# Performance work log

Measured on AMD Instinct MI355X. Metric: run time of the kernel, lower is better.

## Reference

```python
import jax, jax.numpy as jnp
from jax import lax
import numpy as np

D_MODEL = 1024
BATCH = 1
SEQ = 16384
DEPTH = 4

HEAD_DIM = 64
ROPE_THETA = 10000.0
LN_EPS = 1e-5
NEG_INF = -1e30
Q_BLOCK = 128

NSA_HEADS = 8
NSA_GROUPS = 2
NSA_HPG = NSA_HEADS // NSA_GROUPS
NSA_Q_W = NSA_HEADS * HEAD_DIM
NSA_KV_W = NSA_GROUPS * HEAD_DIM
CMP_LEN = 32
CMP_STRIDE = 16
CMP_HIDDEN = 128
SLC_BLOCK = 64
SLC_RATIO = SLC_BLOCK // CMP_STRIDE
SLC_TOPK = 16
NSA_WINDOW = 512
FORCE_SCORE = 1e6

DIL_PAIRS = ((128, 1), (512, 4), (2048, 16))
DIL_HPG = 4
DIL_HEADS = DIL_HPG * 3
DIL_W = DIL_HEADS * HEAD_DIM
DIL_OUT_W = DIL_HPG * HEAD_DIM

SGU_CHUNK = 128
SGU_GROUPS = 4
SGU_GROUP_CH = 128
SGU_WIDTH = SGU_GROUPS * SGU_GROUP_CH

FFN_DIM = 2816

N_BRANCH = 3
IN_COLS = NSA_Q_W + 6 * NSA_KV_W + N_BRANCH * NSA_HEADS + 3 * DIL_W + 2 * SGU_WIDTH + N_BRANCH * D_MODEL

DEEPNORM_ALPHA = (2 * DEPTH) ** 0.25
DEEPNORM_BETA = (8 * DEPTH) ** -0.25


def layer_norm(x, g, b):
    xf = x.astype(jnp.float32)
    mu = jnp.mean(xf, axis=-1, keepdims=True)
    var = jnp.mean(jnp.square(xf - mu), axis=-1, keepdims=True)
    return ((xf - mu) * lax.rsqrt(var + LN_EPS) * g + b).astype(x.dtype)


def swiglu(x, w_gate, w_up, w_down):
    return (jax.nn.silu(x @ w_gate) * (x @ w_up)) @ w_down


def rope_tables(seq):
    inv = 1.0 / (ROPE_THETA ** (jnp.arange(0, HEAD_DIM, 2, dtype=jnp.float32) / HEAD_DIM))
    ang = jnp.arange(seq, dtype=jnp.float32)[:, None] * inv[None, :]
    return jnp.cos(ang), jnp.sin(ang)


def apply_rope(x, cos, sin):
    half = HEAD_DIM // 2
    shape = (1, x.shape[1]) + (1,) * (x.ndim - 3) + (half,)
    c = cos.reshape(shape).astype(x.dtype)
    s = sin.reshape(shape).astype(x.dtype)
    x1, x2 = x[..., :half], x[..., half:]
    return jnp.concatenate([x1 * c - x2 * s, x2 * c + x1 * s], axis=-1)


def masked_softmax(scores, mask):
    s = jnp.where(mask, scores.astype(jnp.float32), NEG_INF)
    m = jnp.max(s, axis=-1, keepdims=True)
    e = jnp.exp(s - m) * mask
    den = jnp.sum(e, axis=-1, keepdims=True)
    p = e / jnp.maximum(den, 1e-30)
    lse = m[..., 0] + jnp.log(jnp.maximum(den[..., 0], 1e-30))
    return p, lse


def compress_blocks(x, pos, w1, w2):
    B, S, G, Dh = x.shape
    n_cmp = S // CMP_STRIDE
    xp = jnp.pad(x, ((0, 0), (0, CMP_STRIDE), (0, 0), (0, 0)))
    sub = xp.reshape(B, n_cmp + 1, CMP_STRIDE, G, Dh)
    blk = jnp.concatenate([sub[:, :-1], sub[:, 1:]], axis=2) + pos[None, None, :, None, :]
    flat = blk.transpose(0, 1, 3, 2, 4).reshape(B, n_cmp, G, CMP_LEN * Dh)
    return jax.nn.gelu(flat @ w1) @ w2


def nsa_mixer(q, k_c, v_c, k_s, v_s, k_w, v_w, gate, pk_pos, pk_w1, pk_w2, pv_pos, pv_w1, pv_w2, cos, sin):
    B, S = q.shape[:2]
    G, HPG, Dh = NSA_GROUPS, NSA_HPG, HEAD_DIM
    scale = Dh ** -0.5
    n_cmp = S // CMP_STRIDE
    n_slc = S // SLC_BLOCK
    n_blk = S // Q_BLOCK
    top_k = min(SLC_TOPK, n_slc)
    q = q.reshape(B, S, G, HPG, Dh)
    q_rot = apply_rope(q, cos, sin)
    k_s = apply_rope(k_s, cos, sin)
    k_w = apply_rope(k_w, cos, sin)
    kc = compress_blocks(k_c, pk_pos, pk_w1, pk_w2)
    vc = compress_blocks(v_c, pv_pos, pv_w1, pv_w2)
    c_end = jnp.arange(n_cmp) * CMP_STRIDE + (CMP_LEN - 1)
    ks_b = k_s.reshape(B, n_slc, SLC_BLOCK, G, Dh).transpose(0, 3, 1, 2, 4)
    vs_b = v_s.reshape(B, n_slc, SLC_BLOCK, G, Dh).transpose(0, 3, 1, 2, 4)
    kw_p = jnp.pad(k_w, ((0, 0), (NSA_WINDOW, 0), (0, 0), (0, 0)))
    vw_p = jnp.pad(v_w, ((0, 0), (NSA_WINDOW, 0), (0, 0), (0, 0)))
    slc_idx = jnp.arange(n_slc)
    bi = jnp.arange(B)[:, None, None, None]
    gi = jnp.arange(G)[None, :, None, None]

    def block_fn(args):
        blk, qr, qp = args
        t = blk * Q_BLOCK + jnp.arange(Q_BLOCK)
        s_c = jnp.einsum('bqghd,bngd->bghqn', qr, kc) * scale
        p_c, _ = masked_softmax(s_c, c_end[None, :] <= t[:, None])
        o_c = jnp.einsum('bghqn,bngd->bqghd', p_c.astype(vc.dtype), vc)
        imp = jnp.pad(jnp.sum(p_c, axis=2), ((0, 0), (0, 0), (0, 0), (1, SLC_RATIO - 1)))
        p_slc = imp[..., :n_cmp].reshape(B, G, Q_BLOCK, n_slc, SLC_RATIO).sum(-1) + imp[..., SLC_RATIO::SLC_RATIO]
        cur = (t // SLC_BLOCK)[:, None]
        forced = (slc_idx[None] == 0) | (slc_idx[None] == cur) | (slc_idx[None] == cur - 1)
        future = slc_idx[None] * SLC_BLOCK > t[:, None]
        sel_score = jnp.where(forced, FORCE_SCORE, jnp.where(future, -1.0, p_slc))
        _, idx = lax.top_k(sel_score, top_k)
        kg = ks_b[bi, gi, idx].reshape(B, G, Q_BLOCK, top_k * SLC_BLOCK, Dh)
        vg = vs_b[bi, gi, idx].reshape(B, G, Q_BLOCK, top_k * SLC_BLOCK, Dh)
        kpos = (idx[..., None] * SLC_BLOCK + jnp.arange(SLC_BLOCK)).reshape(B, G, Q_BLOCK, top_k * SLC_BLOCK)
        s_s = jnp.einsum('bqghd,bgqkd->bghqk', qp, kg) * scale
        p_s, _ = masked_softmax(s_s, (kpos <= t[None, None, :, None])[:, :, None])
        o_s = jnp.einsum('bghqk,bgqkd->bqghd', p_s.astype(vg.dtype), vg)
        kw = lax.dynamic_slice_in_dim(kw_p, blk * Q_BLOCK, Q_BLOCK + NSA_WINDOW, axis=1)
        vw = lax.dynamic_slice_in_dim(vw_p, blk * Q_BLOCK, Q_BLOCK + NSA_WINDOW, axis=1)
        kpos_w = blk * Q_BLOCK - NSA_WINDOW + jnp.arange(Q_BLOCK + NSA_WINDOW)
        diff = t[:, None] - kpos_w[None, :]
        m_w = (diff >= 0) & (diff < NSA_WINDOW) & (kpos_w[None, :] >= 0)
        s_w = jnp.einsum('bqghd,bkgd->bghqk', qp, kw) * scale
        p_w, _ = masked_softmax(s_w, m_w)
        o_w = jnp.einsum('bghqk,bkgd->bqghd', p_w.astype(vw.dtype), vw)
        return o_c, o_s, o_w

    def to_blocks(x):
        return jnp.moveaxis(x.reshape(B, n_blk, Q_BLOCK, G, HPG, Dh), 1, 0)

    o_c, o_s, o_w = lax.map(block_fn, (jnp.arange(n_blk), to_blocks(q), to_blocks(q_rot)))
    back = lambda o: jnp.moveaxis(o, 0, 1).reshape(B, S, G, HPG, Dh)
    g = jax.nn.sigmoid(gate.reshape(B, S, G, HPG, N_BRANCH))[..., None]
    o = g[..., 0, :] * back(o_c) + g[..., 1, :] * back(o_s) + g[..., 2, :] * back(o_w)
    return o.reshape(B, S, NSA_Q_W)


def dilated_group(q, k, v, span, dil):
    B, S, Hg, Dh = q.shape
    unit = dil * Q_BLOCK
    s_pad = -(-S // unit) * unit
    m_len = s_pad // dil
    n_sub = m_len // Q_BLOCK

    def to_sub(x):
        x = jnp.pad(x, ((0, 0), (0, s_pad - S), (0, 0), (0, 0)))
        x = x.reshape(B, m_len, dil, Hg, Dh).transpose(0, 2, 1, 3, 4)
        return x.reshape(B, dil, n_sub, Q_BLOCK, Hg, Dh)

    def with_prev(x):
        prev = jnp.pad(x, ((0, 0), (0, 0), (1, 0), (0, 0), (0, 0), (0, 0)))[:, :, :-1]
        return jnp.concatenate([prev, x], axis=3)

    qs = to_sub(q)
    ks = with_prev(to_sub(k))
    vs = with_prev(to_sub(v))
    scores = jnp.einsum('brnqhd,brnkhd->brnhqk', qs, ks) * (Dh ** -0.5)
    qi = jnp.arange(Q_BLOCK)[:, None] + Q_BLOCK
    ki = jnp.arange(2 * Q_BLOCK)[None, :]
    delta = qi - ki
    band = (delta >= 0) & (delta <= span)
    first = (jnp.arange(n_sub) == 0)[:, None, None] & (ki < Q_BLOCK)[None]
    mask = (band[None] & ~first)[:, None]
    p, lse = masked_softmax(scores, mask)
    o = jnp.einsum('brnhqk,brnkhd->brnqhd', p.astype(vs.dtype), vs)
    o = o.reshape(B, dil, m_len, Hg, Dh).transpose(0, 2, 1, 3, 4).reshape(B, s_pad, Hg, Dh)[:, :S]
    lse = lse.transpose(0, 1, 2, 4, 3).reshape(B, dil, m_len, Hg).transpose(0, 2, 1, 3).reshape(B, s_pad, Hg)[:, :S]
    return o, lse


def dilated_mixer(q, k, v, cos, sin):
    B, S = q.shape[:2]
    q = apply_rope(q.reshape(B, S, DIL_HEADS, HEAD_DIM), cos, sin)
    k = apply_rope(k.reshape(B, S, DIL_HEADS, HEAD_DIM), cos, sin)
    v = v.reshape(B, S, DIL_HEADS, HEAD_DIM)
    outs, lses = [], []
    for gidx, (win, dil) in enumerate(DIL_PAIRS):
        hs = slice(gidx * DIL_HPG, (gidx + 1) * DIL_HPG)
        o, lse = dilated_group(q[:, :, hs], k[:, :, hs], v[:, :, hs], win // dil, dil)
        outs.append(o)
        lses.append(lse)
    w = jax.nn.softmax(jnp.stack(lses, axis=0), axis=0)
    o = jnp.sum(w[..., None].astype(v.dtype) * jnp.stack(outs, axis=0), axis=0)
    return o.reshape(B, S, DIL_OUT_W)


def sgu_mixer(uv, ln_g, ln_b, w_s, b_s):
    B, S, _ = uv.shape
    uv = jax.nn.gelu(uv)
    u, v = uv[..., :SGU_WIDTH], uv[..., SGU_WIDTH:]
    v = layer_norm(v, ln_g, ln_b)
    vc = v.reshape(B, S // SGU_CHUNK, SGU_CHUNK, SGU_GROUPS, SGU_GROUP_CH)
    causal = jnp.tril(jnp.ones((SGU_CHUNK, SGU_CHUNK), dtype=bool))
    ws = jnp.where(causal[None], w_s, 0)
    sv = jnp.einsum('gts,bnsgc->bntgc', ws, vc) + b_s.T[None, None, :, :, None]
    return u * sv.reshape(B, S, SGU_WIDTH)


def token_mixing(h, w_in, pk_pos, pk_w1, pk_w2, pv_pos, pv_w1, pv_w2, sgu_ln_g, sgu_ln_b, sgu_w, sgu_b,
                 w_branch_a, w_branch_b, w_branch_c, w_out, cos, sin):
    sizes = [NSA_Q_W] + [NSA_KV_W] * 6 + [N_BRANCH * NSA_HEADS, DIL_W, DIL_W, DIL_W, 2 * SGU_WIDTH, N_BRANCH * D_MODEL]
    z = h @ w_in
    parts = jnp.split(z, np.cumsum(sizes)[:-1].tolist(), axis=-1)
    q_a, kc, vc, ks, vs, kw, vw, g_a, q_b, k_b, v_b, uv, g_m = parts
    B, S, _ = h.shape
    kv = lambda t: t.reshape(B, S, NSA_GROUPS, HEAD_DIM)
    y_a = nsa_mixer(q_a, kv(kc), kv(vc), kv(ks), kv(vs), kv(kw), kv(vw), g_a,
                    pk_pos, pk_w1, pk_w2, pv_pos, pv_w1, pv_w2, cos, sin) @ w_branch_a
    y_b = dilated_mixer(q_b, k_b, v_b, cos, sin) @ w_branch_b
    y_c = sgu_mixer(uv, sgu_ln_g, sgu_ln_b, sgu_w, sgu_b) @ w_branch_c
# ... rest of the reference not shown
```

## Files before the change

### kernel.hip

```cpp
#include <hip/hip_runtime.h>
#include <hip/hip_cooperative_groups.h>
#include <cstdio>
#include <cstdint>
#include <cmath>
namespace cg = cooperative_groups;
namespace pg8 {
#define PG8_LAS __attribute__((address_space(3)))
typedef unsigned short bf16_t;
typedef short bf16x8 __attribute__((ext_vector_type(8)));
typedef float f32x4 __attribute__((ext_vector_type(4)));
typedef unsigned u32x4 __attribute__((ext_vector_type(4)));
constexpr int BM = 256, BK = 64, HALF = 128, HTB = HALF * BK * 2  , STAGE_BYTES = 8 * HTB, NXCD = 8, WGM = 8;

__host__ __device__ __forceinline__ int lds_byte(int r, int c) { const int st = (r >> 4) * 2 + (c >> 5), rr = r & 15, cc = c & 31, ob = rr * 64 + cc * 2; return st * 1024 + (ob ^ (((ob >> 9) & 1) << 5)); }
__host__ __device__ __forceinline__ void stage_rc(int b, int& R, int& C) { const int st = b / 1024, sb = b % 1024, swz = sb ^ (((sb >> 9) & 1) << 5); R = (st >> 1) * 16 + swz / 64; C = (st & 1) * 32 + (swz % 64) / 2; }
__host__ __device__ __forceinline__ int perm32(int rho) { const int n = rho >> 4, i = rho & 15; return 8 * (i >> 2) + 4 * n + (i & 3); }

struct Unit { int pm, pn; };
struct Gemm { const bf16_t* A; const bf16_t* Bt; int M, N, K; };

struct StaticOrder {
    int nM, nN, nwg, G, c;
    __host__ __device__ void init(int M, int N, int G_, int c_) { nM = M / BM; nN = N / BM; nwg = nM * nN; G = G_; c = c_; }
    __host__ __device__ bool next(int i, Unit& u) const {
// ... 418 lines not shown
        int r = it; const float* src; int ldw, col0, kb, dg, K; size_t dbase;
        if (r < 2 * I_GU) { const int f = r >= I_GU; if (f) r -= I_GU; kb = r / 176; dg = r % 176; const int pn = dg >> 3, q = dg & 7;
            src = (q < 4) ? (f ? g2 : g1) : (f ? u2 : u1); ldw = FF; col0 = 128 * pn + 32 * (q & 3); K = 1024; dbase = f ? W_GU2 : W_GU1; }
        else if ((r -= 2 * I_GU) < 2 * I_D) { const int f = r >= I_D; if (f) r -= I_D; kb = r / 32; dg = r % 32; src = f ? d2 : d1; ldw = D; col0 = 32 * dg; K = FF; dbase = f ? W_D2 : W_D1; }
        else if ((r -= 2 * I_D) < I_IN) { kb = r / 248; dg = r % 248; src = win; ldw = INC; col0 = win_col0(dg); K = 1024; dbase = W_IN; }
        else if ((r -= I_IN) < I_A) { kb = r / 32; dg = r % 32; src = wa; ldw = D; col0 = 32 * dg; K = 512; dbase = W_A; }
        else if ((r -= I_A) < I_A) { kb = r / 32; dg = r % 32; src = wc; ldw = D; col0 = 32 * dg; K = 512; dbase = W_C; }
        else if ((r -= I_A) < I_B) { kb = r / 32; dg = r % 32; src = wb; ldw = D; col0 = 32 * dg; K = 256; dbase = W_B; }
        else if ((r -= I_B) < I_O) { kb = r / 32; dg = r % 32; src = wo; ldw = D; col0 = 32 * dg; K = 1024; dbase = W_O; }
        else if ((r -= I_O) < 2 * I_P1) { const int f = r >= I_P1; if (f) r -= I_P1; kb = r / 4; dg = r % 4; src = f ? pvw1 : pkw1; ldw = 128; col0 = 32 * dg; K = 2048; dbase = f ? W_P1V : W_P1K; }
        else { r -= 2 * I_P1; const int f = r >= I_P2; if (f) r -= I_P2; kb = r / 2; dg = r % 2; src = f ? pvw2 : pkw2; ldw = 64; col0 = 32 * dg; K = 128; dbase = f ? W_P2V : W_P2K; }
        transpose_item(src, ldw, col0, kb * 64, (bf16_t*)(ws + dbase) + (size_t)dg * 32 * K + kb * 64, K, scr, lane);
    }
    { const float* sw = a->in[18] + (size_t)l * 4 * 128 * 128; bf16_t* o = (bf16_t*)(ws + W_SGU);
      for (int i = bid * NTHR + tid; i < 4 * 128 * 128; i += G * NTHR) { const int t = (i >> 7) & 127, s = i & 127; o[i] = (bf16_t)f2bf(s <= t ? sw[i] : 0.f); } }
    for (int o = gw; o < 256; o += NGW) {
        const int which = o >> 7, c = o & 127;
        const float* pos = a->in[which ? 13 : 10] + (size_t)l * 2048; const float* w1 = which ? pvw1 : pkw1;
        float s = 0.f;
        for (int kk = lane; kk < 2048; kk += 64) s += pos[kk] * w1[(size_t)kk * 128 + c];
        s = wave_sum(s);
        if (lane == 0) ((float*)(ws + W_PB))[o] = s;
    }
    if (l == 0) {
        const f32x4* x4 = (const f32x4*)a->in[0]; u32x2* xb = (u32x2*)(ws + WS_XB);
        for (size_t i = (size_t)bid * NTHR + tid; i < (size_t)S * D / 4; i += (size_t)G * NTHR) { const f32x4 v = x4[i]; u32x2 w; w.x = pk2(v[0], v[1]); w.y = pk2(v[2], v[3]); xb[i] = w; }
        float* ct = (float*)(ws + WS_COS); float* st = (float*)(ws + WS_SIN);
        for (int i = bid * NTHR + tid; i < S * 32; i += G * NTHR) {
            const int t = i >> 5, d = i & 31;
            const float angf = (float)t * a->inv[d];
            const double ang = (double)angf;
            const double kq = rint(ang * 0.63661977236758134308);
            const double rr = (ang - kq * 1.57079632673412561417) - kq * 6.07710050650619224932e-11;
            const double r2 = rr * rr;
#define DC(x) ([](double v_) { asm volatile("" : "+s"(v_)); return v_; }(x))
            double sn = DC(1.0 / 6227020800.0); sn = sn * r2 + DC(-1.0 / 39916800); sn = sn * r2 + DC(1.0 / 362880); sn = sn * r2 + DC(-1.0 / 5040); sn = sn * r2 + DC(1.0 / 120); sn = sn * r2 + DC(-1.0 / 6); sn = rr + rr * r2 * sn;
            double cs = DC(-1.0 / 87178291200.0); cs = cs * r2 + DC(1.0 / 479001600); cs = cs * r2 + DC(-1.0 / 3628800); cs = cs * r2 + DC(1.0 / 40320); cs = cs * r2 + DC(-1.0 / 720); cs = cs * r2 + DC(1.0 / 24); cs = cs * r2 + DC(-0.5); cs = 1.0 + r2 * cs;
#undef DC
            const int qd = ((int)kq) & 3;
            const double c = qd == 0 ? cs : qd == 1 ? -sn : qd == 2 ? -cs : sn;
            const double s = qd == 0 ? sn : qd == 1 ? cs : qd == 2 ? -sn : -cs;
            ct[i] = (float)c; st[i] = (float)s;
        }
    }
}

__device__ __forceinline__ void ln_phase(const float* V, const float* gam, const float* bet, float* X, bf16_t* XB, int tid, int bid, int G) {
    const int lane = tid & 63, wave = tid >> 6;
    const int gw = bid * 8 + wave, NGW = G * 8;
    f32x4 gv[4], bv[4];
#pragma unroll
    for (int j = 0; j < 4; ++j) { gv[j] = ((const f32x4*)gam)[64 * j + lane]; bv[j] = ((const f32x4*)bet)[64 * j + lane]; }
    for (int m = gw; m < S; m += NGW) {
        const f32x4* xr = (const f32x4*)(V + (size_t)m * D) + lane;
        f32x4 v[4]; float s = 0.f;
#pragma unroll
        for (int j = 0; j < 4; ++j) { v[j] = xr[64 * j]; s += (v[j][0] + v[j][1]) + (v[j][2] + v[j][3]); }
        const float mean = wave_sum(s) * (1.f / D); float s2 = 0.f;
#pragma unroll
        for (int j = 0; j < 4; ++j) { v[j] = v[j] - mean; s2 += (v[j][0] * v[j][0] + v[j][1] * v[j][1]) + (v[j][2] * v[j][2] + v[j][3] * v[j][3]); }
        const float rstd = 1.0f / sqrtf(wave_sum(s2) * (1.f / D) + LN_EPS);
        f32x4* xo = (f32x4*)(X + (size_t)m * D) + lane; u32x2* bo = (u32x2*)(XB + (size_t)m * D) + lane;
#pragma unroll
        for (int j = 0; j < 4; ++j) { const f32x4 y = v[j] * rstd * gv[j] + bv[j]; xo[64 * j] = y; u32x2 w; w.x = pk2(y[0], y[1]); w.y = pk2(y[2], y[3]); bo[64 * j] = w; }
    }
}

constexpr int RP = 144;
struct KFrag { bf16x8 a0, a1, b0, b1; };
__device__ __forceinline__ KFrag load_kfrag(LAS const unsigned char* Kt, int lane) {
    const int r = lane & 15, g = lane >> 4;
    LAS const unsigned char* ka = Kt + (8 * (r >> 2) + (r & 3)) * RP + g * 16;
    KFrag k; k.a0 = *(LAS const bf16x8*)ka; k.a1 = *(LAS const bf16x8*)(ka + 64); k.b0 = *(LAS const bf16x8*)(ka + 4 * RP); k.b1 = *(LAS const bf16x8*)(ka + 4 * RP + 64);
    return k;
}
__device__ __forceinline__ void load_vfrag(bf16x8 (&vf)[4], LAS const unsigned char* Vt, int lane) {
    const int r = lane & 15, g = lane >> 4;
    LAS const unsigned char* vb = Vt + (8 * g + (r >> 2)) * RP + (lane & 3) * 8;
#pragma unroll
    for (int c = 0; c < 4; ++c) vf[c] = cat8(tr_read(vb + c * 32), tr_read(vb + 4 * RP + c * 32));
}
__device__ __forceinline__ void scores8(float (&s)[8], const KFrag& k, const bf16x8 (&qf)[2]) {
    const f32x4 z = {0.f, 0.f, 0.f, 0.f};
    f32x4 sa = mfma16(k.a0, qf[0], z); sa = mfma16(k.a1, qf[1], sa);
    f32x4 sb = mfma16(k.b0, qf[0], z); sb = mfma16(k.b1, qf[1], sb);
    s[0] = sa[0]; s[1] = sa[1]; s[2] = sa[2]; s[3] = sa[3]; s[4] = sb[0]; s[5] = sb[1]; s[6] = sb[2]; s[7] = sb[3];
}
__device__ __forceinline__ float rmax4(float v) { v = fmaxf(v, __shfl_xor(v, 16)); return fmaxf(v, __shfl_xor(v, 32)); }
__device__ __forceinline__ float rsum4(float v) { v += __shfl_xor(v, 16); return v + __shfl_xor(v, 32); }

__device__ __forceinline__ void attn_tile_step(float& m, float& l, f32x4 (&o)[4], const bf16x8 (&qf)[2], const KFrag& k, const bf16x8 (&vf)[4], unsigned vmask) {
    float s[8]; scores8(s, k, qf);
    float mx = -1e30f;
#pragma unroll
    for (int e = 0; e < 8; ++e) { s[e] = ((vmask >> e) & 1u) ? s[e] * QK_SC : -1e30f; mx = fmaxf(mx, s[e]); }
    mx = rmax4(mx);
    const float mn = fmaxf(m, mx), corr = fexp2(m - mn);
    float p[8], rs = 0.f;
#pragma unroll
    for (int e = 0; e < 8; ++e) { p[e] = ((vmask >> e) & 1u) ? fexp2(s[e] - mn) : 0.f; rs += p[e]; }
    rs = rsum4(rs);
    l = l * corr + rs; m = mn;
    const bf16x8 pf = pack8(p);
#pragma unroll
    for (int c = 0; c < 4; ++c) { o[c] = o[c] * corr; o[c] = mfma16(vf[c], pf, o[c]); }
}

__device__ __forceinline__ void win_phase(unsigned char* ws, LAS unsigned char* lds, int tid, int bid, int G) {
    const int lane = tid & 63, wave = tid >> 6, r = lane & 15, g = lane >> 4;
    const bf16_t* Q = (const bf16_t*)(ws + WS_QAT); const bf16_t* Kg = (const bf16_t*)(ws + WS_KW); const bf16_t* Vg = (const bf16_t*)(ws + WS_VW);
    const float* GA = (const float*)(ws + WS_GA); float* OA32 = (float*)(ws + WS_OA32);
    LAS unsigned char* Kl = lds; LAS unsigned char* Vl = lds + 128 * RP;
    for (int u = bid; u < 512; u += G) {
        const int tile = u >> 1, grp = u & 1, t0 = tile * 64;
        const int kstart = t0 >= 512 ? t0 - 512 : 0, kend = t0 + 64;
        const int tw = t0 + 8 * wave;
        bf16x8 qf[2][2]; float m[2], l[2]; f32x4 o[2][4];
#pragma unroll
        for (int qt = 0; qt < 2; ++qt) {
            const int tok = tw + 4 * qt + (r >> 2), head = r & 3;
            const bf16_t* qp = Q + (size_t)tok * 512 + (grp * 4 + head) * 64 + 8 * g;
            qf[qt][0] = *(const bf16x8*)qp; qf[qt][1] = *(const bf16x8*)(qp + 32);
            m[qt] = -1e30f; l[qt] = 0.f;
#pragma unroll
            for (int c = 0; c < 4; ++c) o[qt][c] = (f32x4){0.f, 0.f, 0.f, 0.f};
        }
        for (int kc = kstart; kc < kend; kc += 128) {
            const int nrows = (kend - kc) < 128 ? (kend - kc) : 128;
            __syncthreads();
            for (int c = tid; c < nrows * 8; c += NTHR) { const int i = c >> 3, pc = c & 7;
                *(LAS u32x4*)(Kl + i * RP + pc * 16) = *(const u32x4*)(Kg + (size_t)(kc + i) * 128 + grp * 64 + pc * 8);
                *(LAS u32x4*)(Vl + i * RP + pc * 16) = *(const u32x4*)(Vg + (size_t)(kc + i) * 128 + grp * 64 + pc * 8); }
            __syncthreads();
            for (int st = 0; st < nrows / 32; ++st) {
                const int k0 = kc + 32 * st;
                if (k0 + 31 < tw - 511 || k0 > tw + 7) continue;
                const KFrag kf = load_kfrag(Kl + st * 32 * RP, lane);
                bf16x8 vf[4]; load_vfrag(vf, Vl + st * 32 * RP, lane);
#pragma unroll
                for (int qt = 0; qt < 2; ++qt) {
                    const int t = tw + 4 * qt + (r >> 2); unsigned vm = 0;
#pragma unroll
                    for (int e = 0; e < 8; ++e) { const int dlt = t - (k0 + 8 * g + e); vm |= (dlt >= 0 && dlt < 512) ? (1u << e) : 0u; }
                    attn_tile_step(m[qt], l[qt], o[qt], qf[qt], kf, vf, vm);
                }
            }
        }
#pragma unroll
        for (int qt = 0; qt < 2; ++qt) {
            const int tok = tw + 4 * qt + (r >> 2), head = r & 3, hh = grp * 4 + head;
            const float sc = GA[(size_t)tok * 24 + hh * 3 + 2] / fmaxf(l[qt], 1e-30f);
#pragma unroll
            for (int c = 0; c < 4; ++c) *(f32x4*)(OA32 + (size_t)tok * 512 + hh * 64 + 16 * c + 4 * g) = o[qt][c] * sc;
        }
    }
}

__device__ __forceinline__ void dil_phase(unsigned char* ws, LAS unsigned char* lds, int tid, int bid, int G) {
    const int lane = tid & 63, wave = tid >> 6, r = lane & 15, g = lane >> 4;
    const bf16_t* Q = (const bf16_t*)(ws + WS_QB); const bf16_t* Kg = (const bf16_t*)(ws + WS_KB); const bf16_t* Vg = (const bf16_t*)(ws + WS_VB);
    bf16_t* OD = (bf16_t*)(ws + WS_OD); float* LSE = (float*)(ws + WS_LSE);
    LAS unsigned char* Kl = lds; LAS unsigned char* Vl = lds + 256 * RP;
    for (int u = bid; u < 1536; u += G) {
        const int h = u >> 7, rem = u & 127, gi = h >> 2, hi = h & 3, dil = 1 << (2 * gi), nsub = 128 >> (2 * gi), rr = rem / nsub, n = rem % nsub;
        const int mbase = 128 * n - 128;
        __syncthreads();
        for (int c = tid; c < 256 * 8; c += NTHR) { const int i = c >> 3, pc = c & 7; const int mk = mbase + i;
            u32x4 kv = {0, 0, 0, 0}, vv = {0, 0, 0, 0};
            if (mk >= 0) { const size_t off = (size_t)(mk * dil + rr) * 768 + h * 64 + pc * 8; kv = *(const u32x4*)(Kg + off); vv = *(const u32x4*)(Vg + off); }
            *(LAS u32x4*)(Kl + i * RP + pc * 16) = kv; *(LAS u32x4*)(Vl + i * RP + pc * 16) = vv; }
        __syncthreads();
        const int mq = 128 * n + 16 * wave + r, tq = mq * dil + rr;
        bf16x8 qf[2]; { const bf16_t* qp = Q + (size_t)tq * 768 + h * 64 + 8 * g; qf[0] = *(const bf16x8*)qp; qf[1] = *(const bf16x8*)(qp + 32); }
        float m = -1e30f, l = 0.f; f32x4 o[4];
#pragma unroll
        for (int c = 0; c < 4; ++c) o[c] = (f32x4){0.f, 0.f, 0.f, 0.f};
        const int start = (16 * wave) & ~31;
        for (int st = 0; st < 5; ++st) {
            const int i0 = start + 32 * st;
            const KFrag kf = load_kfrag(Kl + i0 * RP, lane);
            bf16x8 vf[4]; load_vfrag(vf, Vl + i0 * RP, lane);
            unsigned vm = 0;
#pragma unroll
            for (int e = 0; e < 8; ++e) { const int mk = mbase + i0 + 8 * g + e; const int dlt = mq - mk; vm |= (dlt >= 0 && dlt <= 128 && mk >= 0) ? (1u << e) : 0u; }
            attn_tile_step(m, l, o, qf, kf, vf, vm);
        }
        const float il = 1.0f / fmaxf(l, 1e-30f);
        bf16_t* op = OD + ((size_t)gi * S + tq) * 256 + hi * 64 + 4 * g;
#pragma unroll
        for (int c = 0; c < 4; ++c) { u32x2 w; w.x = pk2(o[c][0] * il, o[c][1] * il); w.y = pk2(o[c][2] * il, o[c][3] * il); *(u32x2*)(op + 16 * c) = w; }
        if (g == 0) LSE[((size_t)gi * S + tq) * 4 + hi] = m + log2f(fmaxf(l, 1e-30f));
    }
}
__device__ __forceinline__ void dil_combine(unsigned char* ws, int tid, int bid, int G) {
    const bf16_t* OD = (const bf16_t*)(ws + WS_OD); const float* LSE = (const float*)(ws + WS_LSE); bf16_t* OB = (bf16_t*)(ws + WS_OB);
    for (int i = bid * NTHR + tid; i < S * 32; i += G * NTHR) {
        const int t = i >> 5, hi = (i >> 3) & 3, ch = i & 7;
        const float l0 = LSE[(size_t)t * 4 + hi], l1 = LSE[((size_t)S + t) * 4 + hi], l2 = LSE[((size_t)2 * S + t) * 4 + hi];
        const float mx = fmaxf(l0, fmaxf(l1, l2));
        float w0 = fexp2(l0 - mx), w1 = fexp2(l1 - mx), w2 = fexp2(l2 - mx); const float iw = 1.0f / (w0 + w1 + w2); w0 *= iw; w1 *= iw; w2 *= iw;
        const size_t off = (size_t)t * 256 + hi * 64 + ch * 8;
        const u32x4 a = *(const u32x4*)(OD + off), b = *(const u32x4*)(OD + (size_t)S * 256 + off), c = *(const u32x4*)(OD + (size_t)2 * S * 256 + off);
        u32x4 w;
        w.x = pk2(w0 * bflo(a.x) + w1 * bflo(b.x) + w2 * bflo(c.x), w0 * bfhi(a.x) + w1 * bfhi(b.x) + w2 * bfhi(c.x));
        w.y = pk2(w0 * bflo(a.y) + w1 * bflo(b.y) + w2 * bflo(c.y), w0 * bfhi(a.y) + w1 * bfhi(b.y) + w2 * bfhi(c.y));
        w.z = pk2(w0 * bflo(a.z) + w1 * bflo(b.z) + w2 * bflo(c.z), w0 * bfhi(a.z) + w1 * bfhi(b.z) + w2 * bfhi(c.z));
        w.w = pk2(w0 * bflo(a.w) + w1 * bflo(b.w) + w2 * bflo(c.w), w0 * bfhi(a.w) + w1 * bfhi(b.w) + w2 * bfhi(c.w));
        *(u32x4*)(OB + off) = w;
    }
}

__device__ __forceinline__ void sgu_phase(ArgsP a, unsigned char* ws, int l, LAS unsigned char* lds, int tid, int bid, int G) {
    constexpr int VRP = 272;
    const int lane = tid & 63, wave = tid >> 6, r = lane & 15, g = lane >> 4;
    const bf16_t* UVG = (const bf16_t*)(ws + WS_UVG); bf16_t* OC = (bf16_t*)(ws + WS_OC); const bf16_t* WSB = (const bf16_t*)(ws + W_SGU);
    const float* lng = a->in[16] + (size_t)l * 512; const float* lnb = a->in[17] + (size_t)l * 512; const float* sb = a->in[19] + (size_t)l * 512;
    LAS unsigned char* vh = lds;
    for (int u = bid; u < 512; u += G) {
        const int n = u >> 2, grp = u & 3, t0 = n * 128;
        __syncthreads();
        for (int tt = 0; tt < 16; ++tt) {
            const int tl = 16 * wave + tt;
            const u32x4 w = *(const u32x4*)(UVG + (size_t)(t0 + tl) * 1024 + 512 + 8 * lane);
            float v[8] = {bflo(w.x), bfhi(w.x), bflo(w.y), bfhi(w.y), bflo(w.z), bfhi(w.z), bflo(w.w), bfhi(w.w)};
            float s = 0.f;
#pragma unroll
            for (int e = 0; e < 8; ++e) s += v[e];
            const float mean = wave_sum(s) * (1.f / 512); float s2 = 0.f;
#pragma unroll
            for (int e = 0; e < 8; ++e) { v[e] -= mean; s2 += v[e] * v[e]; }
            const float rstd = 1.0f / sqrtf(wave_sum(s2) * (1.f / 512) + LN_EPS);
            if ((lane >> 4) == grp) {
                float y[8];
#pragma unroll
                for (int e = 0; e < 8; ++e) y[e] = v[e] * rstd * lng[8 * lane + e] + lnb[8 * lane + e];
                u32x4 o; o.x = pk2(y[0], y[1]); o.y = pk2(y[2], y[3]); o.z = pk2(y[4], y[5]); o.w = pk2(y[6], y[7]);
                *(LAS u32x4*)(vh + tl * VRP + (8 * lane - 128 * grp) * 2) = o;
            }
        }
        __syncthreads();
        f32x4 acc[8];
#pragma unroll
        for (int c = 0; c < 8; ++c) acc[c] = (f32x4){0.f, 0.f, 0.f, 0.f};
        const int nst = (16 * wave + 15) / 32 + 1;
        for (int ks = 0; ks < nst; ++ks) {
            const bf16x8 bfr = *(const bf16x8*)(WSB + ((size_t)grp * 128 + 16 * wave + r) * 128 + 32 * ks + 8 * g);
            LAS const unsigned char* vb = vh + (32 * ks + 8 * g + (r >> 2)) * VRP + (lane & 3) * 8;
#pragma unroll
            for (int c = 0; c < 8; ++c) { const bf16x8 af = cat8(tr_read(vb + c * 32), tr_read(vb + 4 * VRP + c * 32)); acc[c] = mfma16(af, bfr, acc[c]); }
        }
        const int tl = 16 * wave + r; const float bias = sb[grp * 128 + tl];
        const bf16_t* up = UVG + (size_t)(t0 + tl) * 1024 + grp * 128 + 4 * g; bf16_t* op = OC + (size_t)(t0 + tl) * 512 + grp * 128 + 4 * g;
#pragma unroll
        for (int c = 0; c < 8; ++c) { const u32x2 uw = *(const u32x2*)(up + 16 * c);
            u32x2 w; w.x = pk2(bflo(uw.x) * (acc[c][0] + bias), bfhi(uw.x) * (acc[c][1] + bias)); w.y = pk2(bflo(uw.y) * (acc[c][2] + bias), bfhi(uw.y) * (acc[c][3] + bias));
            *(u32x2*)(op + 16 * c) = w; }
    }
}

__device__ __forceinline__ void cmp_mlp_phase(unsigned char* ws, LAS unsigned char* lds, int tid, int bid, int G) {
    const int lane = tid & 63, wave = tid >> 6, r = lane & 15, g = lane >> 4;
    LAS float* red = (LAS float*)lds; LAS unsigned char* hid = lds + 65536;
    for (int u = bid; u < 256; u += G) {
        const int which = u >> 7, grp = (u >> 6) & 1, rt = u & 63;
        const bf16_t* src = (const bf16_t*)(ws + (which ? WS_VC : WS_KC)); const bf16_t* w1t = (const bf16_t*)(ws + (which ? W_P1V : W_P1K)); const bf16_t* w2t = (const bf16_t*)(ws + (which ? W_P2V : W_P2K));
        const float* pb = (const float*)(ws + W_PB) + which * 128; bf16_t* dst = (bf16_t*)(ws + (which ? WS_VCMP : WS_KCMP));
        f32x4 acc[8];
#pragma unroll
        for (int c = 0; c < 8; ++c) acc[c] = (f32x4){0.f, 0.f, 0.f, 0.f};
        for (int ks = 0; ks < 8; ++ks) {
            const int j = 4 * wave + (ks >> 1), d0 = (ks & 1) * 32 + 8 * g, tok = 16 * (16 * rt + r) + j;
            bf16x8 af = {0, 0, 0, 0, 0, 0, 0, 0};
            if (tok < S) af = *(const bf16x8*)(src + (size_t)tok * 128 + grp * 64 + d0);
#pragma unroll
            for (int c = 0; c < 8; ++c) { const bf16x8 bfr = *(const bf16x8*)(w1t + (size_t)(16 * c + r) * 2048 + 256 * wave + 32 * ks + 8 * g); acc[c] = mfma16(af, bfr, acc[c]); }
        }
        __syncthreads();
#pragma unroll
        for (int c = 0; c < 8; ++c)
#pragma unroll
            for (int i = 0; i < 4; ++i) red[wave * 2048 + (4 * g + i) * 128 + 16 * c + r] = acc[c][i];
        __syncthreads();
#pragma unroll
        for (int q = 0; q < 4; ++q) { const int idx = tid * 4 + q, row = idx >> 7, col = idx & 127; float s = pb[col];
#pragma unroll
            for (int w = 0; w < 8; ++w) s += red[w * 2048 + idx];
            *(LAS bf16_t*)(hid + row * 272 + col * 2) = (bf16_t)f2bf(gelu_tanh(s)); }
        __syncthreads();
        if (wave < 4) {
            f32x4 a2 = {0.f, 0.f, 0.f, 0.f};
#pragma unroll
            for (int ks = 0; ks < 4; ++ks) { const bf16x8 af = *(LAS const bf16x8*)(hid + r * 272 + (32 * ks + 8 * g) * 2); const bf16x8 bfr = *(const bf16x8*)(w2t + (size_t)(16 * wave + r) * 128 + 32 * ks + 8 * g); a2 = mfma16(af, bfr, a2); }
#pragma unroll
            for (int i = 0; i < 4; ++i) dst[((size_t)grp * 1024 + 16 * rt + 4 * g + i) * 64 + 16 * wave + r] = (bf16_t)f2bf(a2[i]);
        }
    }
}

__device__ __forceinline__ void cmp_attn_phase(unsigned char* ws, LAS unsigned char* lds, int tid, int bid, int G) {
    const int lane = tid & 63, wave = tid >> 6, r = lane & 15, g = lane >> 4;
    const bf16_t* Q = (const bf16_t*)(ws + WS_QAR); const float* GA = (const float*)(ws + WS_GA); const float* OA32 = (const float*)(ws + WS_OA32); float* OA32B = (float*)(ws + WS_OA32B); unsigned* SEL = (unsigned*)(ws + WS_SEL);
    LAS unsigned char* Kl = lds; LAS unsigned char* Vl = lds + 128 * RP; LAS float* pslc = (LAS float*)(lds + 65536);
    for (int u = bid; u < 1024; u += G) {
        const int tile = u >> 1, grp = u & 1, t0 = tile * 32;
        const bf16_t* Kg = (const bf16_t*)(ws + WS_KCMP) + (size_t)grp * 1024 * 64; const bf16_t* Vg = (const bf16_t*)(ws + WS_VCMP) + (size_t)grp * 1024 * 64;
        const int nk = t0 / 16 + 1;
        const int tokl = 4 * wave + (r >> 2), tok = t0 + tokl, head = r & 3, hh = grp * 4 + head;
        bf16x8 qf[2]; { const bf16_t* qp = Q + (size_t)tok * 512 + hh * 64 + 8 * g; qf[0] = *(const bf16x8*)qp; qf[1] = *(const bf16x8*)(qp + 32); }
        __syncthreads();
        for (int i = tid; i < 32 * 256; i += NTHR) pslc[i] = 0.f;
        float m = -1e30f, l = 0.f;
        const int crow = tid >> 3, cpc = tid & 7;
        u32x4 kr0, kr1, vr0, vr1;
        kr0 = *(const u32x4*)(Kg + (size_t)crow * 64 + cpc * 8); kr1 = *(const u32x4*)(Kg + (size_t)(crow + 64) * 64 + cpc * 8);
        for (int kc = 0; kc < nk; kc += 128) {
            __syncthreads();
            *(LAS u32x4*)(Kl + crow * RP + cpc * 16) = kr0; *(LAS u32x4*)(Kl + (crow + 64) * RP + cpc * 16) = kr1;
            __syncthreads();
            { const int kn = (kc + 128 < nk) ? kc + 128 : 0;
              kr0 = *(const u32x4*)(Kg + (size_t)(kn + crow) * 64 + cpc * 8); kr1 = *(const u32x4*)(Kg + (size_t)(kn + crow + 64) * 64 + cpc * 8); }
            const int nst = ((nk - kc) < 128 ? (nk - kc) : 128);
            for (int st = 0; st * 32 < nst; ++st) {
                const KFrag kf = load_kfrag(Kl + st * 32 * RP, lane);
                float s[8]; scores8(s, kf, qf);
                float mx = -1e30f; unsigned vm = 0;
#pragma unroll
                for (int e = 0; e < 8; ++e) { const int nn = kc + 32 * st + 8 * g + e; const bool ok = 16 * nn + 31 <= tok; vm |= ok ? (1u << e) : 0u; s[e] = ok ? s[e] * QK_SC : -1e30f; mx = fmaxf(mx, s[e]); }
                mx = rmax4(mx);
                const float mn = fmaxf(m, mx); float rs = 0.f;
#pragma unroll
                for (int e = 0; e < 8; ++e) rs += ((vm >> e) & 1u) ? fexp2(s[e] - mn) : 0.f;
                rs = rsum4(rs);
                l = l * fexp2(m - mn) + rs; m = mn;
            }
        }
        const float il = 1.0f / fmaxf(l, 1e-30f);
        f32x4 o[4];
#pragma unroll
        for (int c = 0; c < 4; ++c) o[c] = (f32x4){0.f, 0.f, 0.f, 0.f};
        vr0 = *(const u32x4*)(Vg + (size_t)crow * 64 + cpc * 8); vr1 = *(const u32x4*)(Vg + (size_t)(crow + 64) * 64 + cpc * 8);
        for (int kc = 0; kc < nk; kc += 128) {
            __syncthreads();
            *(LAS u32x4*)(Kl + crow * RP + cpc * 16) = kr0; *(LAS u32x4*)(Kl + (crow + 64) * RP + cpc * 16) = kr1;
            *(LAS u32x4*)(Vl + crow * RP + cpc * 16) = vr0; *(LAS u32x4*)(Vl + (crow + 64) * RP + cpc * 16) = vr1;
            __syncthreads();
            if (kc + 128 < nk) { const int kn = kc + 128;
              kr0 = *(const u32x4*)(Kg + (size_t)(kn + crow) * 64 + cpc * 8); kr1 = *(const u32x4*)(Kg + (size_t)(kn + crow + 64) * 64 + cpc * 8);
              vr0 = *(const u32x4*)(Vg + (size_t)(kn + crow) * 64 + cpc * 8); vr1 = *(const u32x4*)(Vg + (size_t)(kn + crow + 64) * 64 + cpc * 8); }
            const int nst = ((nk - kc) < 128 ? (nk - kc) : 128);
            for (int st = 0; st * 32 < nst; ++st) {
                const KFrag kf = load_kfrag(Kl + st * 32 * RP, lane);
                bf16x8 vf[4]; load_vfrag(vf, Vl + st * 32 * RP, lane);
                float s[8]; scores8(s, kf, qf);
                float p[8];
#pragma unroll
                for (int e = 0; e < 8; ++e) { const int nn = kc + 32 * st + 8 * g + e; const bool ok = 16 * nn + 31 <= tok; p[e] = ok ? fexp2(s[e] * QK_SC - m) * il : 0.f; }
                const bf16x8 pf = pack8(p);
#pragma unroll
                for (int c = 0; c < 4; ++c) o[c] = mfma16(vf[c], pf, o[c]);
                float A = (p[0] + p[1]) + (p[2] + p[3]), B = p[3] + (p[4] + p[5]) + (p[6] + p[7]), C = p[7];
                A += __shfl_xor(A, 1); A += __shfl_xor(A, 2); B += __shfl_xor(B, 1); B += __shfl_xor(B, 2); C += __shfl_xor(C, 1); C += __shfl_xor(C, 2);
                if ((lane & 3) == 0) {
                    const int j0 = (kc + 32 * st) / 4 + 2 * g; float* pp = (float*)(pslc + tokl * 256);
                    atomicAdd(pp + j0, A);
                    if (j0 + 1 < 256) atomicAdd(pp + j0 + 1, B);
                    if (j0 + 2 < 256) atomicAdd(pp + j0 + 2, C);
                }
            }
        }
        { const float sc = GA[(size_t)tok * 24 + hh * 3 + 0];
#pragma unroll
          for (int c = 0; c < 4; ++c) { const size_t off = (size_t)tok * 512 + hh * 64 + 16 * c + 4 * g; *(f32x4*)(OA32B + off) = *(const f32x4*)(OA32 + off) + o[c] * sc; } }
        __syncthreads();
        {
            float v[4][4]; unsigned selb[4];
#pragma unroll
            for (int tk = 0; tk < 4; ++tk) { const int tl = 4 * wave + tk, t = t0 + tl, cur = t >> 6; selb[tk] = 0;
#pragma unroll
                for (int i = 0; i < 4; ++i) { const int j = lane + 64 * i; v[tk][i] = (j > cur) ? -1.f : ((j == 0 || j == cur || j == cur - 1) ? 1e6f : pslc[tl * 256 + j]); } }
            for (int it = 0; it < 16; ++it) {
                float wv[4]; int wj[4];
#pragma unroll
                for (int tk = 0; tk < 4; ++tk) { float bv = v[tk][0]; int bi = 0;
#pragma unroll
                    for (int i = 1; i < 4; ++i) if (v[tk][i] > bv) { bv = v[tk][i]; bi = i; }
                    wv[tk] = bv; wj[tk] = lane + 64 * bi; }
#pragma unroll
                for (int off = 32; off >= 1; off >>= 1) {
#pragma unroll
                    for (int tk = 0; tk < 4; ++tk) { const float ov = __shfl_xor(wv[tk], off); const int oj = __shfl_xor(wj[tk], off); if (ov > wv[tk] || (ov == wv[tk] && oj < wj[tk])) { wv[tk] = ov; wj[tk] = oj; } }
                }
#pragma unroll
                for (int tk = 0; tk < 4; ++tk) if (wv[tk] >= 0.f && (wj[tk] & 63) == lane) { const int idx = wj[tk] >> 6; selb[tk] |= 1u << idx;
#pragma unroll
                    for (int i = 0; i < 4; ++i) if (i == idx) v[tk][i] = -2.f; }
            }
#pragma unroll
            for (int tk = 0; tk < 4; ++tk) { const int t = t0 + 4 * wave + tk;
#pragma unroll
                for (int i = 0; i < 4; ++i) { const unsigned long long bm = __ballot((selb[tk] >> i) & 1u);
                    if (lane == 0) { SEL[((size_t)t * 2 + grp) * 8 + 2 * i] = (unsigned)bm; SEL[((size_t)t * 2 + grp) * 8 + 2 * i + 1] = (unsigned)(bm >> 32); } } }
        }
    }
}

__device__ __forceinline__ void slc_phase(unsigned char* ws, LAS unsigned char* lds, int tid, int bid, int G) {
    const int lane = tid & 63, wave = tid >> 6, r = lane & 15, g = lane >> 4;
    const bf16_t* Q = (const bf16_t*)(ws + WS_QAT); const bf16_t* Kg = (const bf16_t*)(ws + WS_KS); const bf16_t* Vg = (const bf16_t*)(ws + WS_VS);
    const float* GA = (const float*)(ws + WS_GA); const float* OA32 = (const float*)(ws + WS_OA32B); bf16_t* OA = (bf16_t*)(ws + WS_OA); const unsigned* SEL = (const unsigned*)(ws + WS_SEL);
    constexpr int KVB = 128 * RP;
    LAS unsigned* selm = (LAS unsigned*)(lds + 4 * KVB); LAS unsigned* uni = (LAS unsigned*)(lds + 4 * KVB + 2048); LAS unsigned* blist = (LAS unsigned*)(lds + 4 * KVB + 4096);
    for (int u = bid; u < 512; u += G) {
        const int tile = u >> 1, grp = u & 1, t0 = tile * 64, cur = tile;
        __syncthreads();
        selm[tid] = SEL[((size_t)(t0 + (tid >> 3)) * 2 + grp) * 8 + (tid & 7)];
        __syncthreads();
        if (tid < 8) { unsigned x = 0; for (int i = 0; i < 64; ++i) x |= selm[i * 8 + tid]; uni[tid] = x; }
        __syncthreads();
        if (tid < 256) {
            const int wq = tid >> 5; unsigned below = 0, total = 0;
#pragma unroll
            for (int w = 0; w < 8; ++w) { const unsigned x = uni[w]; const unsigned pc = __builtin_popcount(x); total += pc; below += (w < wq) ? pc : 0u; }
            const unsigned mine = uni[wq];
            if ((mine >> (tid & 31)) & 1u) blist[below + __builtin_popcount(mine & ((1u << (tid & 31)) - 1u))] = tid;
            if (tid == 0) blist[256] = total;
        }
        __syncthreads();
        const int nblk = __builtin_amdgcn_readfirstlane((int)blist[256]);
        const int tw = t0 + 8 * wave;
        bf16x8 qf[2][2]; float mr[2], l[2]; f32x4 o[2][4]; unsigned mw[2][8];
#pragma unroll
        for (int qt = 0; qt < 2; ++qt) {
            const int tok = tw + 4 * qt + (r >> 2), head = r & 3;
            const bf16_t* qp = Q + (size_t)tok * 512 + (grp * 4 + head) * 64 + 8 * g; const bf16_t* kp = Kg + (size_t)tok * 128 + grp * 64 + 8 * g;
            qf[qt][0] = *(const bf16x8*)qp; qf[qt][1] = *(const bf16x8*)(qp + 32);
            float d = 0.f;
#pragma unroll
            for (int hf = 0; hf < 2; ++hf) { const u32x4 a = __builtin_bit_cast(u32x4, qf[qt][hf]); const u32x4 b = *(const u32x4*)(kp + 32 * hf);
                d += bflo(a.x) * bflo(b.x) + bfhi(a.x) * bfhi(b.x) + bflo(a.y) * bflo(b.y) + bfhi(a.y) * bfhi(b.y) + bflo(a.z) * bflo(b.z) + bfhi(a.z) * bfhi(b.z) + bflo(a.w) * bflo(b.w) + bfhi(a.w) * bfhi(b.w); }
            mr[qt] = rsum4(d) * QK_SC; l[qt] = 0.f;
#pragma unroll
            for (int c = 0; c < 4; ++c) o[qt][c] = (f32x4){0.f, 0.f, 0.f, 0.f};
#pragma unroll
            for (int w = 0; w < 8; ++w) mw[qt][w] = selm[(8 * wave + 4 * qt + (r >> 2)) * 8 + w];
        }
        const int srow = tid >> 3, spc = tid & 7;
        const int nrounds = (nblk + 3) >> 2;
        u32x4 kreg[4], vreg[4];
#pragma unroll
        for (int b = 0; b < 4; ++b) { kreg[b] = (u32x4){0, 0, 0, 0}; vreg[b] = (u32x4){0, 0, 0, 0};
            if (b < nblk) { const int jj = __builtin_amdgcn_readfirstlane((int)blist[b]); const size_t off = (size_t)(64 * jj + srow) * 128 + grp * 64 + spc * 8; kreg[b] = *(const u32x4*)(Kg + off); vreg[b] = *(const u32x4*)(Vg + off); } }
        for (int rd = 0; rd < nrounds; ++rd) {
            __syncthreads();
#pragma unroll
            for (int b = 0; b < 4; ++b) { LAS unsigned char* kb = lds + b * KVB; *(LAS u32x4*)(kb + srow * RP + spc * 16) = kreg[b]; *(LAS u32x4*)(kb + 64 * RP + srow * RP + spc * 16) = vreg[b]; }
            __syncthreads();
#pragma unroll
            for (int b = 0; b < 4; ++b) { const int jb = (rd + 1) * 4 + b;
                if (jb < nblk) { const int jj = __builtin_amdgcn_readfirstlane((int)blist[jb]); const size_t off = (size_t)(64 * jj + srow) * 128 + grp * 64 + spc * 8; kreg[b] = *(const u32x4*)(Kg + off); vreg[b] = *(const u32x4*)(Vg + off); } }
            for (int b = 0; b < 4; ++b) {
                const int jb = rd * 4 + b; if (jb >= nblk) break;
                const int j = __builtin_amdgcn_readfirstlane((int)blist[jb]);
                LAS unsigned char* Kl = lds + b * KVB; LAS unsigned char* Vl = Kl + 64 * RP;
                bool bit[2]; bool need[2];
#pragma unroll
                for (int qt = 0; qt < 2; ++qt) {
                    unsigned wsel = mw[qt][0];
#pragma unroll
                    for (int w = 1; w < 8; ++w) wsel = ((j >> 5) == w) ? mw[qt][w] : wsel;
                    bit[qt] = (wsel >> (j & 31)) & 1u; need[qt] = __ballot(bit[qt]) != 0ull;
                }
                if (need[0] || need[1]) {
                    const bool diag = (j == cur);
#pragma unroll
                    for (int st = 0; st < 2; ++st) {
                        const KFrag kf = load_kfrag(Kl + st * 32 * RP, lane);
                        bf16x8 vf[4]; load_vfrag(vf, Vl + st * 32 * RP, lane);
#pragma unroll
                        for (int qt = 0; qt < 2; ++qt) {
                            if (!need[qt]) continue;
                            const int t = tw + 4 * qt + (r >> 2);
                            float s[8], p[8]; scores8(s, kf, qf[qt]);
#pragma unroll
                            for (int e = 0; e < 8; ++e) { const int key = 64 * j + 32 * st + 8 * g + e; const bool ok = bit[qt] && (!diag || key <= t); p[e] = ok ? fexp2(s[e] * QK_SC - mr[qt]) : 0.f; l[qt] += p[e]; }
                            const bf16x8 pf = pack8(p);
#pragma unroll
                            for (int c = 0; c < 4; ++c) o[qt][c] = mfma16(vf[c], pf, o[qt][c]);
                        }
                    }
                }
            }
        }
#pragma unroll
        for (int qt = 0; qt < 2; ++qt) {
            const int tok = tw + 4 * qt + (r >> 2), head = r & 3, hh = grp * 4 + head;
            const float sc = GA[(size_t)tok * 24 + hh * 3 + 1] / fmaxf(rsum4(l[qt]), 1e-30f);
#pragma unroll
            for (int c = 0; c < 4; ++c) { const size_t off = (size_t)tok * 512 + hh * 64 + 16 * c + 4 * g; const f32x4 b = *(const f32x4*)(OA32 + off); const f32x4 v = b + o[qt][c] * sc;
                u32x2 w; w.x = pk2(v[0], v[1]); w.y = pk2(v[2], v[3]); *(u32x2*)(OA + off) = w; }
        }
    }
}

__device__ __forceinline__ ArgsP opqa() { ArgsP p = (ArgsP)__builtin_amdgcn_kernarg_segment_ptr(); asm volatile("" : "+s"(p)); return p; }
#ifndef MIX_MASK
#define MIX_MASK 0xff
#endif
__global__ void __launch_bounds__(NTHR, 2) fwd_kernel(Args a) {
    extern __shared__ __attribute__((aligned(16))) unsigned char lds_raw[];
    LAS unsigned char* lds = (LAS unsigned char*)lds_raw;
    cg::grid_group grid = cg::this_grid();
    const int tid0 = threadIdx.x, bid0 = blockIdx.x, G0 = gridDim.x;
    #define WSP ArgsP ap = opqa(); int tid = tid0, bid = bid0, G = G0; asm volatile("" : "+v"(tid), "+s"(bid), "+s"(G)); unsigned char* ws = ap->ws; bf16_t* XB = (bf16_t*)(ws + WS_XB); float* V32 = (float*)(ws + WS_V32); bf16_t* H = (bf16_t*)(ws + WS_H); (void)XB; (void)V32; (void)H;
#pragma unroll 1
    for (int l0 = 0; l0 < DEPTH; ++l0) {
        int l = l0; asm volatile("" : "+s"(l));
        { WSP prologue_phase(ap, l, lds, tid, bid, G); }
        grid.sync();
        { WSP pg8::Gemm g{XB, (const bf16_t*)(ws + W_GU1), S, 5632, 1024}; pg8::StaticOrder so; so.init(S, 5632, G, bid); EpiFfn e{H};
          pg8::gemm_phase<EpiFfn, pg8::StaticOrder, true, true>(lds, g, so, e); }
        grid.sync();
        { WSP pg8::Gemm g{H, (const bf16_t*)(ws + W_D1), S, 1024, FF}; pg8::StaticOrder so; so.init(S, 1024, G, bid); EpiRes e{l == 0 ? ap->in[0] : ap->out, V32, 0.5f};
          pg8::gemm_phase<EpiRes, pg8::StaticOrder, true, true>(lds, g, so, e); }
        grid.sync();
        { WSP ln_phase(V32, ap->in[1] + (size_t)l * 3 * D, ap->in[2] + (size_t)l * 3 * D, ap->out, XB, tid, bid, G); }
        grid.sync();
        { WSP pg8::Gemm g{XB, (const bf16_t*)(ws + W_IN), S, NZ, 1024}; pg8::StaticOrder so; so.init(S, NZ, G, bid); EpiZ e{ws};
          pg8::gemm_phase<EpiZ, pg8::StaticOrder, true, true>(lds, g, so, e); }
        grid.sync();
        { WSP cmp_mlp_phase(ws, lds, tid, bid, G); }
        { WSP sgu_phase(ap, ws, l, lds, tid, bid, G); }
        { WSP dil_phase(ws, lds, tid, bid, G); }
        { WSP win_phase(ws, lds, tid, bid, G); }
        grid.sync();
        { WSP dil_combine(ws, tid, bid, G); }
        { WSP cmp_attn_phase(ws, lds, tid, bid, G); }
        grid.sync();
        { WSP slc_phase(ws, lds, tid, bid, G); }
        grid.sync();
        { WSP pg8::Gemm g{(const bf16_t*)(ws + WS_OA), (const bf16_t*)(ws + W_A), S, 1024, 512}; pg8::StaticOrder so; so.init(S, 1024, G, bid); EpiGate e{(const bf16_t*)(ws + WS_GM), (float*)(ws + WS_M32), (bf16_t*)(ws + WS_MB), 0, 0};
          pg8::gemm_phase<EpiGate, pg8::StaticOrder, true, true>(lds, g, so, e); }
        { WSP pg8::Gemm g{(const bf16_t*)(ws + WS_OB), (const bf16_t*)(ws + W_B), S, 1024, 256}; pg8::StaticOrder so; so.init(S, 1024, G, bid); EpiGate e{(const bf16_t*)(ws + WS_GM), (float*)(ws + WS_M32), (bf16_t*)(ws + WS_MB), 1024, 1};
          pg8::gemm_phase<EpiGate, pg8::StaticOrder, true, true>(lds, g, so, e); }
        { WSP pg8::Gemm g{(const bf16_t*)(ws + WS_OC), (const bf16_t*)(ws + W_C), S, 1024, 512}; pg8::StaticOrder so; so.init(S, 1024, G, bid); EpiGate e{(const bf16_t*)(ws + WS_GM), (float*)(ws + WS_M32), (bf16_t*)(ws + WS_MB), 2048, 2};
          pg8::gemm_phase<EpiGate, pg8::StaticOrder, true, true>(lds, g, so, e); }
        grid.sync();
        { WSP pg8::Gemm g{(const bf16_t*)(ws + WS_MB), (const bf16_t*)(ws + W_O), S, 1024, 1024}; pg8::StaticOrder so; so.init(S, 1024, G, bid); EpiRes e{ap->out, V32, 1.0f};
          pg8::gemm_phase<EpiRes, pg8::StaticOrder, true, true>(lds, g, so, e); }
        grid.sync();
        { WSP ln_phase(V32, ap->in[1] + (size_t)l * 3 * D + D, ap->in[2] + (size_t)l * 3 * D + D, ap->out, XB, tid, bid, G); }
        grid.sync();
        { WSP pg8::Gemm g{XB, (const bf16_t*)(ws + W_GU2), S, 5632, 1024}; pg8::StaticOrder so; so.init(S, 5632, G, bid); EpiFfn e{H};
          pg8::gemm_phase<EpiFfn, pg8::StaticOrder, true, true>(lds, g, so, e); }
        grid.sync();
        { WSP pg8::Gemm g{H, (const bf16_t*)(ws + W_D2), S, 1024, FF}; pg8::StaticOrder so; so.init(S, 1024, G, bid); EpiRes e{ap->out, V32, 0.5f};
          pg8::gemm_phase<EpiRes, pg8::StaticOrder, true, true>(lds, g, so, e); }
        grid.sync();
        { WSP ln_phase(V32, ap->in[1] + (size_t)l * 3 * D + 2 * D, ap->in[2] + (size_t)l * 3 * D + 2 * D, ap->out, XB, tid, bid, G); }
        grid.sync();
    }
    #undef WSP
}

extern "C" void kernel_launch(void* const* d_in, const int* in_sizes, int n_in, void* d_out, int out_size, void* d_ws, size_t ws_size, hipStream_t stream) {
    static int grid = 0;
    if (grid == 0) {
        if (n_in != 24 || in_sizes[0] != S * D || out_size != S * D || ws_size < WS_END) { fprintf(stderr, "kernel_launch: unexpected shapes (n_in %d, in0 %d, out %d, ws %zu)\n", n_in, n_in > 0 ? in_sizes[0] : -1, out_size, ws_size); grid = -1; return; }
        int dev = 0, cus = 0, per_cu = 0;
        hipGetDevice(&dev); hipDeviceGetAttribute(&cus, hipDeviceAttributeMultiprocessorCount, dev);
        if (hipFuncSetAttribute((const void*)fwd_kernel, hipFuncAttributeMaxDynamicSharedMemorySize, LDS_BYTES) != hipSuccess) { fprintf(stderr, "kernel_launch: hipFuncSetAttribute failed\n"); grid = -1; return; }
        if (hipOccupancyMaxActiveBlocksPerMultiprocessor(&per_cu, (const void*)fwd_kernel, NTHR, LDS_BYTES) != hipSuccess || per_cu < 1) { fprintf(stderr, "kernel_launch: occupancy query gave %d\n", per_cu); per_cu = 1; }
        (void)hipGetLastError();
        grid = cus;
    }
    if (grid < 0) return;
    Args a{};
    for (int i = 0; i < 24; ++i) a.in[i] = (const float*)d_in[i];
    a.out = (float*)d_out; a.ws = (unsigned char*)d_ws;
    for (int d = 0; d < 32; ++d) { const float p = (float)pow(10000.0, (double)d / 32.0); a.inv[d] = 1.0f / p; }
    void* args[] = {&a};
    hipError_t e = hipLaunchCooperativeKernel((const void*)fwd_kernel, dim3(grid), dim3(NTHR), args, LDS_BYTES, stream);
    if (e != hipSuccess) fprintf(stderr, "cooperative launch failed: %s (grid %d)\n", hipGetErrorString(e), grid);
}
```

Baseline: 9.365 ms.

## Replace iterative top-k with radix-select and balance causal tile ordering

The top-16 block selection in the compressed-attention phase used to run 16 rounds of wave-wide argmax shuffles per token. It now finds the 16th-largest key with a bitwise radix threshold search built on ballot/popcount, and breaks ties by lane rank. Separately, the causal tiles in the compressed-attention and selection phases are now visited in serpentine order (forward, then reversed), so each block's strided loop mixes cheap early tiles with expensive late ones. Ties at equal scores are broken by position order within each lane group, which may differ slightly from the old lowest-index-first rule.

```diff
diff --git a/kernel.hip b/kernel.hip
--- a/kernel.hip
+++ b/kernel.hip
@@ -744,7 +744,7 @@
     const bf16_t* Q = (const bf16_t*)(ws + WS_QAR); const float* GA = (const float*)(ws + WS_GA); const float* OA32 = (const float*)(ws + WS_OA32); float* OA32B = (float*)(ws + WS_OA32B); unsigned* SEL = (unsigned*)(ws + WS_SEL);
     LAS unsigned char* Kl = lds; LAS unsigned char* Vl = lds + 128 * RP; LAS float* pslc = (LAS float*)(lds + 65536);
     for (int u = bid; u < 1024; u += G) {
-        const int tile = u >> 1, grp = u & 1, t0 = tile * 32;
+        const int ux = (u & 255) >> 1, uk = u >> 8, tile = uk == 0 ? ux : (uk == 1 ? 255 - ux : (uk == 2 ? 256 + ux : 511 - ux)), grp = u & 1, t0 = tile * 32;
         const bf16_t* Kg = (const bf16_t*)(ws + WS_KCMP) + (size_t)grp * 1024 * 64; const bf16_t* Vg = (const bf16_t*)(ws + WS_VCMP) + (size_t)grp * 1024 * 64;
         const int nk = t0 / 16 + 1;
         const int tokl = 4 * wave + (r >> 2), tok = t0 + tokl, head = r & 3, hh = grp * 4 + head;
@@ -815,33 +815,30 @@
           for (int c = 0; c < 4; ++c) { const size_t off = (size_t)tok * 512 + hh * 64 + 16 * c + 4 * g; *(f32x4*)(OA32B + off) = *(const f32x4*)(OA32 + off) + o[c] * sc; } }
         __syncthreads();
         {
-            float v[4][4]; unsigned selb[4];
-#pragma unroll
-            for (int tk = 0; tk < 4; ++tk) { const int tl = 4 * wave + tk, t = t0 + tl, cur = t >> 6; selb[tk] = 0;
-#pragma unroll
-                for (int i = 0; i < 4; ++i) { const int j = lane + 64 * i; v[tk][i] = (j > cur) ? -1.f : ((j == 0 || j == cur || j == cur - 1) ? 1e6f : pslc[tl * 256 + j]); } }
-            for (int it = 0; it < 16; ++it) {
-                float wv[4]; int wj[4];
-#pragma unroll
-                for (int tk = 0; tk < 4; ++tk) { float bv = v[tk][0]; int bi = 0;
-#pragma unroll
-                    for (int i = 1; i < 4; ++i) if (v[tk][i] > bv) { bv = v[tk][i]; bi = i; }
-                    wv[tk] = bv; wj[tk] = lane + 64 * bi; }
-#pragma unroll
-                for (int off = 32; off >= 1; off >>= 1) {
-#pragma unroll
-                    for (int tk = 0; tk < 4; ++tk) { const float ov = __shfl_xor(wv[tk], off); const int oj = __shfl_xor(wj[tk], off); if (ov > wv[tk] || (ov == wv[tk] && oj < wj[tk])) { wv[tk] = ov; wj[tk] = oj; } }
+            const unsigned long long lt = (1ull << lane) - 1ull;
+#pragma unroll
+            for (int tk = 0; tk < 4; ++tk) {
+                const int tl = 4 * wave + tk, t = t0 + tl, cur = t >> 6;
+                unsigned key[4];
+#pragma unroll
+                for (int i = 0; i < 4; ++i) { const int j = lane + 64 * i;
+                    key[i] = (j > cur) ? 0u : ((j == 0 || j == cur || j == cur - 1) ? 0x7f800000u : (__builtin_bit_cast(unsigned, pslc[tl * 256 + j]) + 1u)); }
+                unsigned T = 0;
+                for (int bit = 30; bit >= 0; --bit) {
+                    const unsigned cand = T | (1u << bit);
+                    const int cnt = __builtin_popcountll(__ballot(key[0] >= cand)) + __builtin_popcountll(__ballot(key[1] >= cand)) + __builtin_popcountll(__ballot(key[2] >= cand)) + __builtin_popcountll(__ballot(key[3] >= cand));
+                    if (cnt >= 16) T = cand;
                 }
-#pragma unroll
-                for (int tk = 0; tk < 4; ++tk) if (wv[tk] >= 0.f && (wj[tk] & 63) == lane) { const int idx = wj[tk] >> 6; selb[tk] |= 1u << idx;
-#pragma unroll
-                    for (int i = 0; i < 4; ++i) if (i == idx) v[tk][i] = -2.f; }
-            }
-#pragma unroll
-            for (int tk = 0; tk < 4; ++tk) { const int t = t0 + 4 * wave + tk;
-#pragma unroll
-                for (int i = 0; i < 4; ++i) { const unsigned long long bm = __ballot((selb[tk] >> i) & 1u);
-                    if (lane == 0) { SEL[((size_t)t * 2 + grp) * 8 + 2 * i] = (unsigned)bm; SEL[((size_t)t * 2 + grp) * 8 + 2 * i + 1] = (unsigned)(bm >> 32); } } }
+                bool sel[4]; int c1 = 0;
+#pragma unroll
+                for (int i = 0; i < 4; ++i) { sel[i] = key[i] > T; c1 += __builtin_popcountll(__ballot(sel[i])); }
+                if (T > 0u) { const int need = 16 - c1; int run = 0;
+#pragma unroll
+                    for (int i = 0; i < 4; ++i) { const bool eq = key[i] == T; const unsigned long long bm = __ballot(eq); const int rank = run + __builtin_popcountll(bm & lt); sel[i] = sel[i] || (eq && rank < need); run += __builtin_popcountll(bm); } }
+#pragma unroll
+                for (int i = 0; i < 4; ++i) { const unsigned long long bm = __ballot(sel[i]);
+                    if (lane == 0) { SEL[((size_t)t * 2 + grp) * 8 + 2 * i] = (unsigned)bm; SEL[((size_t)t * 2 + grp) * 8 + 2 * i + 1] = (unsigned)(bm >> 32); } }
+            }
         }
     }
 }
@@ -853,7 +850,7 @@
     constexpr int KVB = 128 * RP;
     LAS unsigned* selm = (LAS unsigned*)(lds + 4 * KVB); LAS unsigned* uni = (LAS unsigned*)(lds + 4 * KVB + 2048); LAS unsigned* blist = (LAS unsigned*)(lds + 4 * KVB + 4096);
     for (int u = bid; u < 512; u += G) {
-        const int tile = u >> 1, grp = u & 1, t0 = tile * 64, cur = tile;
+        const int ux = (u & 255) >> 1, tile = (u < 256) ? ux : 255 - ux, grp = u & 1, t0 = tile * 64, cur = tile;
         __syncthreads();
         selm[tid] = SEL[((size_t)(t0 + (tid >> 3)) * 2 + grp) * 8 + (tid & 7)];
         __syncthreads();
```

New measurement: 8.617 ms. 8.0% less time.
